# Kernel tuning notes

Measured on AMD Instinct MI355X. Metric: run time of the kernel, lower is better.

## Reference

```python
"""Two-layer hybrid streaming-encoder trunk with parallel head groups (Hymba-style).

Each layer is a single mixer sub-layer with DeepNorm post-normalisation and adaLN
conditioning:
    shift, scale, gate = Linear(silu(c))
    h  = x * (1 + scale) + shift
    p  = h @ W_in                       (one combined projection, columns split among groups)
    yA = PoolMix(a) * silu(gA)          multi-scale trailing-mean pooling, 4 channel groups
    yB = u * (W_s LN(v) + b) * silu(gB) chunked spatial gating, 4 heads, 128-position blocks
    yC = StickBreak(q, k, v) * silu(gC) stick-breaking attention, 8 heads
    x  = LayerNorm(alpha * x + gate * concat(yA, yB, yC) @ W_out)
Inputs:  x (BATCH, SEQ, D_MODEL), c (BATCH, D_MODEL), per-layer weights stacked on DEPTH.
Output:  (BATCH, SEQ, D_MODEL).
"""
import jax, jax.numpy as jnp
from jax import lax
import numpy as np

D_MODEL = 1024
BATCH = 32
SEQ = 2048
DEPTH = 2

CHUNK = 64
HEAD_DIM = 64
POOL_WIDTH = D_MODEL // 4
POOL_WINDOWS = (2, 4, 8, 16)
POOL_GROUPS = len(POOL_WINDOWS)
POOL_GROUP_DIM = POOL_WIDTH // POOL_GROUPS
SGU_WIDTH = D_MODEL // 4
SGU_HEADS = SGU_WIDTH // HEAD_DIM
SGU_BLOCK = 2 * CHUNK
SB_WIDTH = D_MODEL - POOL_WIDTH - SGU_WIDTH
SB_HEADS = SB_WIDTH // HEAD_DIM
ATTN_BLOCK = 2 * CHUNK
IN_WIDTHS = (POOL_WIDTH, POOL_WIDTH,
             SGU_WIDTH, SGU_WIDTH, SGU_WIDTH,
             SB_WIDTH, SB_WIDTH, SB_WIDTH, SB_WIDTH)
IN_WIDTH = sum(IN_WIDTHS)
DN_ALPHA = (2 * DEPTH) ** 0.25
DN_BETA = (8 * DEPTH) ** -0.25
LN_EPS = 1e-5


def _layer_norm(x, g, b):
    xf = x.astype(jnp.float32)
    mu = jnp.mean(xf, axis=-1, keepdims=True)
    var = jnp.mean(jnp.square(xf - mu), axis=-1, keepdims=True)
    y = (xf - mu) * lax.rsqrt(var + LN_EPS)
    return (y * g.astype(jnp.float32) + b.astype(jnp.float32)).astype(x.dtype)


def _pool_mixer(a, w, scale):
    """a: (B,S,POOL_WIDTH). Trailing mean over window w_g minus the token, per-group linear, per-channel scale."""
    B, S, _ = a.shape
    af = a.astype(jnp.float32)
    cs = jnp.cumsum(af, axis=1)
    pos = jnp.arange(S)
    means = []
    for g, win in enumerate(POOL_WINDOWS):
        csg = cs[..., g * POOL_GROUP_DIM:(g + 1) * POOL_GROUP_DIM]
        lag = jnp.pad(csg, ((0, 0), (win, 0), (0, 0)))[:, :S]
        cnt = jnp.minimum(pos + 1, win).astype(jnp.float32)[None, :, None]
        means.append((csg - lag) / cnt)
    mean = jnp.stack(means, axis=2)
    d = (mean - af.reshape(B, S, POOL_GROUPS, POOL_GROUP_DIM)).astype(a.dtype)
    y = jnp.einsum('bsgc,gcd->bsgd', d, w).reshape(B, S, POOL_WIDTH)
    return y * scale


def _spatial_gating(u, v, ln_g, ln_b, w_s, b_s):
    """u, v: (B,S,SGU_WIDTH). u * (W_s LN(v) + b) inside 128-position blocks, chunk-causal mask."""
    B, S, _ = u.shape
    v = _layer_norm(v, ln_g, ln_b)
    t = jnp.arange(SGU_BLOCK)
    mask = (t[None, :] // CHUNK) <= (t[:, None] // CHUNK)
    w = jnp.where(mask[None], w_s, 0.0)
    vb = v.reshape(B, S // SGU_BLOCK, SGU_BLOCK, SGU_HEADS, HEAD_DIM)
    mixed = jnp.einsum('hts,bnshd->bnthd', w, vb) + b_s.T[None, None, :, :, None]
    return u * mixed.reshape(B, S, SGU_WIDTH)


def _stick_breaking(q, k, v):
    """q,k,v: (B,S,SB_WIDTH). A[t,s] = beta[t,s] * prod_{s<j<t}(1-beta[t,j]), s<t, no softmax."""
    B, S, _ = q.shape
    q = q.reshape(B, S, SB_HEADS, HEAD_DIM).transpose(0, 2, 1, 3)
    k = k.reshape(B, S, SB_HEADS, HEAD_DIM).transpose(0, 2, 1, 3)
    v = v.reshape(B, S, SB_HEADS, HEAD_DIM).transpose(0, 2, 1, 3)
    inv_sqrt_d = HEAD_DIM ** -0.5
    outs = []
    for i in range(S // ATTN_BLOCK):
        start = i * ATTN_BLOCK
        end = start + ATTN_BLOCK
        qb = q[:, :, start:end]
        kb = k[:, :, :end]
        vb = v[:, :, :end]
        z = jnp.einsum('bhtd,bhsd->bhts', qb, kb).astype(jnp.float32) * inv_sqrt_d
        tpos = start + jnp.arange(ATTN_BLOCK)
        spos = jnp.arange(end)
        mask = spos[None, :] < tpos[:, None]
        log_beta = jax.nn.log_sigmoid(z)
        log_1m_beta = jnp.where(mask, log_beta - z, 0.0)
        later = lax.cumsum(log_1m_beta, axis=3, reverse=True) - log_1m_beta
        a = jnp.where(mask, jnp.exp(log_beta + later), 0.0)
        outs.append(jnp.einsum('bhts,bhsd->bhtd', a.astype(v.dtype), vb))
    o = jnp.concatenate(outs, axis=2)
    return o.transpose(0, 2, 1, 3).reshape(B, S, SB_WIDTH)


def setup_inputs(seed: int = 0) -> dict:
    key = jax.random.key(seed)
    ks = jax.random.split(key, 16)
    f32 = jnp.float32
    nrm = lambda k, shape, s: jax.random.normal(k, shape, f32) * s
    x = jax.random.normal(ks[0], (BATCH, SEQ, D_MODEL), f32)
    c = jax.random.normal(ks[1], (BATCH, D_MODEL), f32)
    w_in = nrm(ks[2], (DEPTH, D_MODEL, IN_WIDTH), D_MODEL ** -0.5)
    pool_w = nrm(ks[3], (DEPTH, POOL_GROUPS, POOL_GROUP_DIM, POOL_GROUP_DIM), POOL_GROUP_DIM ** -0.5)
    pool_scale = 1.0 + nrm(ks[4], (DEPTH, POOL_WIDTH), 0.05)
    sgu_ln_g = 1.0 + nrm(ks[5], (DEPTH, SGU_WIDTH), 0.02)
    sgu_ln_b = nrm(ks[6], (DEPTH, SGU_WIDTH), 0.02)
    sgu_w = nrm(ks[7], (DEPTH, SGU_HEADS, SGU_BLOCK, SGU_BLOCK), SGU_BLOCK ** -0.5)
    sgu_b = 1.0 + nrm(ks[8], (DEPTH, SGU_HEADS, SGU_BLOCK), 0.02)
    w_out = nrm(ks[9], (DEPTH, D_MODEL, D_MODEL), DN_BETA * D_MODEL ** -0.5)
    ada_w = nrm(ks[10], (DEPTH, D_MODEL, 3 * D_MODEL), D_MODEL ** -0.5)
    ada_b = nrm(ks[11], (DEPTH, 3 * D_MODEL), 0.02)
    ln_g = 1.0 + nrm(ks[12], (DEPTH, D_MODEL), 0.02)
    ln_b = nrm(ks[13], (DEPTH, D_MODEL), 0.02)
    return {"x": x, "c": c, "w_in": w_in, "pool_w": pool_w, "pool_scale": pool_scale,
            "sgu_ln_g": sgu_ln_g, "sgu_ln_b": sgu_ln_b, "sgu_w": sgu_w, "sgu_b": sgu_b,
            "w_out": w_out, "ada_w": ada_w, "ada_b": ada_b, "ln_g": ln_g, "ln_b": ln_b}


def reference(x, c, w_in, pool_w, pool_scale, sgu_ln_g, sgu_ln_b, sgu_w, sgu_b,
              w_out, ada_w, ada_b, ln_g, ln_b):
    splits = list(np.cumsum(IN_WIDTHS)[:-1])
    for l in range(DEPTH):
        mod = jax.nn.silu(c) @ ada_w[l] + ada_b[l]
        shift, scale, gate = jnp.split(mod, 3, axis=-1)
        h = x * (1.0 + scale[:, None, :]) + shift[:, None, :]
        p = h @ w_in[l]
        a, g_a, u, v_sg, g_b, q, k, v_sb, g_c = jnp.split(p, splits, axis=-1)
        y_a = _pool_mixer(a, pool_w[l], pool_scale[l]) * jax.nn.silu(g_a)
        y_b = _spatial_gating(u, v_sg, sgu_ln_g[l], sgu_ln_b[l], sgu_w[l], sgu_b[l]) * jax.nn.silu(g_b)
        y_c = _stick_breaking(q, k, v_sb) * jax.nn.silu(g_c)
        y = jnp.concatenate([y_a, y_b, y_c], axis=-1) @ w_out[l]
        x = _layer_norm(DN_ALPHA * x + gate[:, None, :] * y, ln_g[l], ln_b[l])
    return x
```

## Files before the change

kernel.hip:

```cpp
#include <hip/hip_runtime.h>
#include <hip/hip_cooperative_groups.h>
#include <cstdio>
#include <cstdint>
namespace cg = cooperative_groups;
__device__ __forceinline__ int launder_v(int x) { asm volatile("" : "+v"(x)); return x; }
__device__ __forceinline__ int launder_s(int x) { asm volatile("" : "+s"(x)); return x; }
namespace pg8 {
#define PG8_LAS __attribute__((address_space(3)))
typedef unsigned short bf16_t;
typedef short bf16x8 __attribute__((ext_vector_type(8)));
typedef float f32x4 __attribute__((ext_vector_type(4)));
typedef unsigned u32x4 __attribute__((ext_vector_type(4)));
constexpr int BM = 256, BK = 64, HALF = 128, HTB = HALF * BK * 2  , STAGE_BYTES = 8 * HTB, NXCD = 8, WGM = 8;

__host__ __device__ __forceinline__ int lds_byte(int r, int c) { const int st = (r >> 4) * 2 + (c >> 5), rr = r & 15, cc = c & 31, ob = rr * 64 + cc * 2; return st * 1024 + (ob ^ (((ob >> 9) & 1) << 5)); }
__host__ __device__ __forceinline__ void stage_rc(int b, int& R, int& C) { const int st = b / 1024, sb = b % 1024, swz = sb ^ (((sb >> 9) & 1) << 5); R = (st >> 1) * 16 + swz / 64; C = (st & 1) * 32 + (swz % 64) / 2; }
__host__ __device__ __forceinline__ int perm32(int rho) { const int n = rho >> 4, i = rho & 15; return 8 * (i >> 2) + 4 * n + (i & 3); }

struct Unit { int pm, pn; };
struct Gemm { const bf16_t* A; const bf16_t* Bt; int M, N, K; };

struct StaticOrder {
    int nM, nN, nwg, G, c;
    __host__ __device__ void init(int M, int N, int G_, int c_) { nM = M / BM; nN = N / BM; nwg = nM * nN; G = G_; c = c_; }
// ... 10 lines not shown
__device__ __forceinline__ unsigned cvt_pk_bf16(float lo, float hi) { unsigned r; asm volatile("v_cvt_pk_bf16_f32 %0, %1, %2" : "=v"(r) : "v"(lo), "v"(hi)); return r; }
template <class Epi, class Sched, bool ALIGN_EPI = false, bool SP2 = false>
__device__ __forceinline__ void gemm_phase(PG8_LAS unsigned char* lds, const Gemm g, const Sched& S, const Epi& E) {
    const int tid = launder_v(threadIdx.x), wid = __builtin_amdgcn_readfirstlane(tid >> 6), lane = tid & 63, wr = wid >> 2, wc = wid & 3, fr = lane & 15, fq = lane >> 4;
    const int K = g.K, nt = K / BK;
    unsigned voffA[2], voffB[2];
#pragma unroll
    for (int i = 0; i < 2; ++i) { int R, C; stage_rc(tid * 16 + i * 8192, R, C); const int Rb = Epi::PERM ? ((R & ~31) + perm32(R & 31)) : R;
        voffA[i] = (unsigned)(R * K + C) * 2u; voffB[i] = (unsigned)(Rb * K + C) * 2u; }
    const size_t kstep = (size_t)(BK * 2);
    const size_t hstep = (size_t)HALF * K * 2;
    const size_t tstep = 2 * hstep;
    const unsigned ldsw = (unsigned)wid * 1024u;
    const int aoff = lds_byte(wr * 64 + fr, fq * 8), boff = lds_byte(wc * 32 + fr, fq * 8);
#define PG8_SA(b, h) (((b) * 2 + (h)) * HTB)
#define PG8_SB(b, h) ((4 + (b) * 2 + (h)) * HTB)
#define PG8_STAGE(bufoff, gbase, voff) do { _Pragma("unroll") for (int _i = 0; _i < 2; ++_i) \
        __builtin_amdgcn_global_load_lds((const unsigned*)((const char*)(gbase) + (voff)[_i]), (PG8_LAS unsigned*)(lds + (bufoff) + ldsw + _i * 8192), 16, 0, 0); } while (0)
#define PG8_LDA(dst, b, h) do { _Pragma("unroll") for (int m = 0; m < 4; ++m) _Pragma("unroll") for (int k = 0; k < 2; ++k) dst[m][k] = *(const PG8_LAS bf16x8*)(lds + PG8_SA(b, h) + aoff + m * 2048 + k * 1024); } while (0)
#define PG8_LDB(dst, b, h) do { _Pragma("unroll") for (int n = 0; n < 2; ++n) _Pragma("unroll") for (int k = 0; k < 2; ++k) dst[n][k] = *(const PG8_LAS bf16x8*)(lds + PG8_SB(b, h) + boff + n * 2048 + k * 1024); } while (0)
#define PG8_MMA(ai, bj, At, Bt) do { __builtin_amdgcn_s_setprio(1); _Pragma("unroll") for (int m = 0; m < 4; ++m) _Pragma("unroll") for (int n = 0; n < 2; ++n) _Pragma("unroll") for (int k = 0; k < 2; ++k) \
        acc[ai][bj][m][n] = __builtin_amdgcn_mfma_f32_16x16x32_bf16(Bt[n][k], At[m][k], acc[ai][bj][m][n], 0, 0, 0); __builtin_amdgcn_s_setprio(0); } while (0)
#define PG8_WAIT_V(n) asm volatile("s_waitcnt vmcnt(" #n ")" ::: "memory")
#define PG8_WAIT_L(n) asm volatile("s_waitcnt lgkmcnt(" #n ")" ::: "memory")
#define PG8_BAR __builtin_amdgcn_s_barrier()
#define PG8_SCHED __builtin_amdgcn_sched_barrier(0)
    Unit cur, nxt; int ui = 0;
    if (!S.next(0, cur)) return;
    f32x4 acc[2][2][4][2];
#pragma unroll
    for (int a = 0; a < 2; ++a)
#pragma unroll
        for (int b = 0; b < 2; ++b)
#pragma unroll
            for (int m = 0; m < 4; ++m)
#pragma unroll
                for (int n = 0; n < 2; ++n) acc[a][b][m][n] = (f32x4){0.f, 0.f, 0.f, 0.f};
    bf16x8 At[4][2], B0[2][2], B1[2][2];
    const char* cA = (const char*)g.A + (size_t)cur.pm * tstep; const char* cB = (const char*)g.Bt + (size_t)cur.pn * tstep;
    S.a_ready(cur);
    if constexpr (SP2) {
        PG8_STAGE(PG8_SB(0, 0), cB, voffB); PG8_STAGE(PG8_SB(0, 1), cB + hstep, voffB); PG8_STAGE(PG8_SA(0, 0), cA, voffA); PG8_STAGE(PG8_SA(0, 1), cA + hstep, voffA);
        if (wr == 1) PG8_BAR;
        PG8_WAIT_V(2); PG8_BAR;
        PG8_STAGE(PG8_SB(1, 0), cB + kstep, voffB); PG8_STAGE(PG8_SA(1, 0), cA + kstep, voffA); PG8_STAGE(PG8_SB(1, 1), cB + hstep + kstep, voffB);
        PG8_WAIT_V(6); PG8_BAR;
    } else {
        PG8_STAGE(PG8_SB(0, 0), cB, voffB); PG8_STAGE(PG8_SA(0, 0), cA, voffA); PG8_STAGE(PG8_SB(0, 1), cB + hstep, voffB); PG8_STAGE(PG8_SA(0, 1), cA + hstep, voffA);
        if (wr == 1) PG8_BAR;
        PG8_WAIT_V(4); PG8_BAR;
        PG8_STAGE(PG8_SB(1, 0), cB + kstep, voffB); PG8_STAGE(PG8_SA(1, 0), cA + kstep, voffA); PG8_STAGE(PG8_SB(1, 1), cB + hstep + kstep, voffB);
        PG8_WAIT_V(6); PG8_BAR;
    }
    for (;;) {
        const bool has_next = S.next(ui + 1, nxt);
        const char* nA = has_next ? (const char*)g.A + (size_t)nxt.pm * tstep : cA; const char* nB = has_next ? (const char*)g.Bt + (size_t)nxt.pn * tstep : cB;
        for (int t = 0; t < nt; t += 2) {
            const bool last = (t == nt - 2);
            const char* a1 = cA + (size_t)(t + 1) * kstep;
            const char* a2 = last ? nA : cA + (size_t)(t + 2) * kstep; const char* b2 = last ? nB : cB + (size_t)(t + 2) * kstep;
            const char* a3 = a2 + kstep; const char* b3 = b2 + kstep;
            if (last && has_next) S.a_ready(nxt);
            if constexpr (SP2) {
            PG8_LDB(B0, 0, 0); PG8_LDB(B1, 0, 1); PG8_SCHED; PG8_LDA(At, 0, 0); PG8_STAGE(PG8_SA(1, 1), a1 + hstep, voffA);
            PG8_WAIT_V(8); PG8_WAIT_L(0); PG8_BAR; PG8_MMA(0, 0, At, B0); PG8_MMA(0, 1, At, B1); PG8_BAR; PG8_SCHED;
            PG8_LDA(At, 0, 1); PG8_STAGE(PG8_SB(0, 0), b2, voffB); PG8_STAGE(PG8_SB(0, 1), b2 + hstep, voffB); PG8_STAGE(PG8_SA(0, 0), a2, voffA);
            PG8_WAIT_V(8); PG8_WAIT_L(0); PG8_BAR; PG8_MMA(1, 0, At, B0); PG8_MMA(1, 1, At, B1); PG8_BAR; PG8_SCHED;
            PG8_LDB(B0, 1, 0); PG8_LDB(B1, 1, 1); PG8_SCHED; PG8_LDA(At, 1, 0); PG8_STAGE(PG8_SA(0, 1), a2 + hstep, voffA);
            PG8_WAIT_V(8); PG8_WAIT_L(0); PG8_BAR; PG8_MMA(0, 0, At, B0); PG8_MMA(0, 1, At, B1); PG8_BAR; PG8_SCHED;
            PG8_LDA(At, 1, 1); PG8_STAGE(PG8_SB(1, 0), b3, voffB); PG8_STAGE(PG8_SB(1, 1), b3 + hstep, voffB); PG8_STAGE(PG8_SA(1, 0), a3, voffA);
            PG8_WAIT_V(8); PG8_WAIT_L(0); PG8_BAR; PG8_MMA(1, 0, At, B0); PG8_MMA(1, 1, At, B1); PG8_BAR; PG8_SCHED;
            } else {
            PG8_LDB(B0, 0, 0); PG8_SCHED; PG8_LDA(At, 0, 0); PG8_STAGE(PG8_SA(1, 1), a1 + hstep, voffA);
            PG8_WAIT_L(8); PG8_BAR; PG8_WAIT_L(0); PG8_MMA(0, 0, At, B0); PG8_BAR; PG8_SCHED;
            PG8_LDB(B1, 0, 1); PG8_STAGE(PG8_SB(0, 0), b2, voffB);
            PG8_BAR; PG8_WAIT_L(0); PG8_MMA(0, 1, At, B1); PG8_BAR;
            PG8_LDA(At, 0, 1); PG8_STAGE(PG8_SA(0, 0), a2, voffA);
            PG8_BAR; PG8_WAIT_L(0); PG8_MMA(1, 0, At, B0); PG8_BAR; PG8_SCHED;
            PG8_STAGE(PG8_SB(0, 1), b2 + hstep, voffB);
            PG8_WAIT_V(6); PG8_BAR; PG8_MMA(1, 1, At, B1); PG8_BAR;
            PG8_LDB(B0, 1, 0); PG8_SCHED; PG8_LDA(At, 1, 0); PG8_STAGE(PG8_SA(0, 1), a2 + hstep, voffA);
            PG8_WAIT_L(8); PG8_BAR; PG8_WAIT_L(0); PG8_MMA(0, 0, At, B0); PG8_BAR; PG8_SCHED;
            PG8_LDB(B1, 1, 1); PG8_STAGE(PG8_SB(1, 0), b3, voffB);
            PG8_BAR; PG8_WAIT_L(0); PG8_MMA(0, 1, At, B1); PG8_BAR;
            PG8_LDA(At, 1, 1); PG8_STAGE(PG8_SA(1, 0), a3, voffA);
            PG8_BAR; PG8_WAIT_L(0); PG8_MMA(1, 0, At, B0); PG8_BAR; PG8_SCHED;
            PG8_STAGE(PG8_SB(1, 1), b3 + hstep, voffB);
            PG8_WAIT_V(6); PG8_BAR; PG8_MMA(1, 1, At, B1); PG8_BAR;
            }
        }
        if constexpr (ALIGN_EPI) { if (wr == 0) PG8_BAR; }
        if constexpr (!Epi::AFTER_DRAIN) { E(acc, cur, wr, wc, fr, fq); S.done(cur); }
        if (!has_next) break;
#pragma unroll
        for (int a = 0; a < 2; ++a)
#pragma unroll
            for (int b = 0; b < 2; ++b)
#pragma unroll
                for (int m = 0; m < 4; ++m)
#pragma unroll
                    for (int n = 0; n < 2; ++n) acc[a][b][m][n] = (f32x4){0.f, 0.f, 0.f, 0.f};
        cur = nxt; cA = nA; cB = nB; ++ui;
        if constexpr (ALIGN_EPI) { if (wr == 1) PG8_BAR; }
    }
    PG8_WAIT_V(0);
    if constexpr (!ALIGN_EPI) { if (wr == 0) PG8_BAR; }
    PG8_BAR;
    if constexpr (Epi::AFTER_DRAIN) { E.fused(acc, cur, wr, wc, fr, fq, lds, wid, lane); S.done(cur); }
#undef PG8_SA
#undef PG8_SB
#undef PG8_STAGE
#undef PG8_LDA
#undef PG8_LDB
#undef PG8_MMA
#undef PG8_WAIT_V
#undef PG8_WAIT_L
#undef PG8_BAR
#undef PG8_SCHED
}
}

#define DI __device__ __forceinline__
#define LAS __attribute__((address_space(3)))
typedef unsigned short bf16_t;
typedef short bf16x8 __attribute__((ext_vector_type(8)));
typedef float f32x4 __attribute__((ext_vector_type(4)));
typedef float f32x16 __attribute__((ext_vector_type(16)));
typedef unsigned u32x4 __attribute__((ext_vector_type(4)));
typedef unsigned u32x2 __attribute__((ext_vector_type(2)));
typedef __bf16 bf16x2_t __attribute__((ext_vector_type(2)));
typedef float f32x2_t __attribute__((ext_vector_type(2)));

constexpr int D = 1024, BATCH = 32, SEQ = 2048, MTOK = BATCH * SEQ, NIN = 3328, DEPTH = 2;
constexpr int NP = 1792;
constexpr int C_A = 0, C_GA = 256, C_U = 512, C_VS = 768, C_GB = 1024, C_GC = 1280;
constexpr size_t QKV_PAIR = (size_t)SEQ * 64;
constexpr size_t QKV_ONE = (size_t)BATCH * 8 * QKV_PAIR;
constexpr float DN_ALPHA = 1.41421356237309515f;
constexpr float LN_EPS = 1e-5f;
constexpr float LOG2E = 1.44269504088896341f;

constexpr size_t WS_WIN = 0;
constexpr size_t WS_WOUT = WS_WIN + (size_t)DEPTH * NIN * D * 2;
constexpr size_t WS_MOD = WS_WOUT + (size_t)DEPTH * D * D * 2;
constexpr size_t WS_HB = WS_MOD + (size_t)DEPTH * BATCH * 3 * D * 4;
constexpr size_t WS_P = WS_HB + (size_t)MTOK * D * 2;
constexpr size_t WS_QKV = WS_P + (size_t)MTOK * NP * 2;
constexpr size_t WS_Y = WS_QKV + 3 * QKV_ONE * 2;
constexpr size_t WS_R0 = WS_Y + (size_t)MTOK * D * 2;
constexpr size_t WS_R1 = WS_R0 + (size_t)MTOK * D * 2;
constexpr size_t WS_PSTAT = WS_R1 + (size_t)MTOK * D * 2;
constexpr size_t WS_RSTAT = WS_PSTAT + (size_t)MTOK * 16 * 2 * 4;
constexpr size_t WS_SGW = WS_RSTAT + (size_t)MTOK * 2 * 4;
constexpr size_t WS_END = WS_SGW + (size_t)DEPTH * 4 * 128 * 128 * 2;

constexpr int LDS_BYTES = 139264;
constexpr int NTHREADS = 512, NWAVES = 8;
#ifndef DUP
#define DUP 0
#endif

struct Params {
    const float *x, *c, *w_in, *pool_w, *pool_scale, *sgu_ln_g, *sgu_ln_b, *sgu_w, *sgu_b, *w_out, *ada_w, *ada_b, *ln_g, *ln_b;
    float* out; unsigned char* ws;
    int ph_lo, ph_hi;
};

DI unsigned pk2(float lo, float hi) { f32x2_t v = {lo, hi}; bf16x2_t b = __builtin_convertvector(v, bf16x2_t); return __builtin_bit_cast(unsigned, b); }
DI float bf2f(unsigned short u) { return __builtin_bit_cast(float, (unsigned)u << 16); }
DI float bflo(unsigned u) { return __builtin_bit_cast(float, u << 16); }
DI float bfhi(unsigned u) { return __builtin_bit_cast(float, u & 0xffff0000u); }
DI float silu_f(float v) { return v * __builtin_amdgcn_rcpf(1.f + __builtin_amdgcn_exp2f(-v * LOG2E)); }
DI float wave_sum(float v) {
#pragma unroll
    for (int o = 1; o < 64; o <<= 1) v += __shfl_xor(v, o);
    return v;
}
DI float swap32(float v, int hh) {
    const unsigned u = __builtin_bit_cast(unsigned, v);
    const auto rr = __builtin_amdgcn_permlane32_swap(u, u, false, false);
    return __builtin_bit_cast(float, hh ? rr[0] : rr[1]);
}
DI int crow(int i, int hh) { return (i & 3) + 8 * (i >> 2) + 4 * hh; }
#define MFMA32(a, b, c) __builtin_amdgcn_mfma_f32_32x32x16_bf16((a), (b), (c), 0, 0, 0)
#define LDS_WAIT() asm volatile("s_waitcnt lgkmcnt(0)" ::: "memory")

struct EpiP {
    static constexpr bool PERM = true, AFTER_DRAIN = false;
    bf16_t* O; bf16_t* QKV;
    DI void operator()(const pg8::f32x4 (&acc)[2][2][4][2], const pg8::Unit& u, int wr, int wc, int fr, int fq) const {
        const int row0 = u.pm * 256 + wr * 64 + fr;
        const bool qkv = (u.pn >= 5 && u.pn < 11);
        bf16_t* base; size_t rstride; int bjstride;
        if (qkv) {
            const int which = (u.pn - 5) >> 1, b = (u.pm * 256) >> 11, s0 = (u.pm * 256) & (SEQ - 1);
            base = QKV + (size_t)which * QKV_ONE + ((size_t)b * 8 + ((u.pn - 5) & 1) * 4 + (wc >> 1)) * QKV_PAIR + (size_t)(s0 + wr * 64 + fr) * 64 + (wc & 1) * 32 + 8 * fq;
            rstride = 64; bjstride = 2 * (int)QKV_PAIR;
        } else {
            const int pcol = (u.pn < 5 ? u.pn * 256 : u.pn * 256 - 1536) + wc * 32 + 8 * fq;
            base = O + (size_t)row0 * NP + pcol; rstride = NP; bjstride = 128;
        }
#pragma unroll
        for (int ai = 0; ai < 2; ++ai)
#pragma unroll
            for (int m = 0; m < 4; ++m) {
                bf16_t* rowp = base + (size_t)(ai * 128 + m * 16) * rstride;
#pragma unroll
                for (int bj = 0; bj < 2; ++bj) {
                    const pg8::f32x4 v0 = acc[ai][bj][m][0], v1 = acc[ai][bj][m][1];
                    u32x4 w; w.x = pk2(v0[0], v0[1]); w.y = pk2(v0[2], v0[3]); w.z = pk2(v1[0], v1[1]); w.w = pk2(v1[2], v1[3]);
                    *(u32x4*)(rowp + (size_t)bj * bjstride) = w;
                }
            }
    }
};
struct EpiRes {
    static constexpr bool PERM = true, AFTER_DRAIN = false;
    const float* xsrc;
    const bf16_t* rsrc;
    const float* rstat;
    const float* lng; const float* lnb;
    const float* gate;
    bf16_t* R; float* pstat;
    DI void operator()(const pg8::f32x4 (&acc)[2][2][4][2], const pg8::Unit& u, int wr, int wc, int fr, int fq) const {
        const int row0 = u.pm * 256 + wr * 64 + fr, col0 = u.pn * 256 + wc * 32 + 8 * fq;
        const int b = (u.pm * 256) >> 11;
        f32x4 ga[2][2];
#pragma unroll
        for (int bj = 0; bj < 2; ++bj)
#pragma unroll
            for (int n = 0; n < 2; ++n) ga[bj][n] = *(const f32x4*)(gate + (size_t)b * 3072 + col0 + bj * 128 + 4 * n);
#pragma unroll
        for (int ai = 0; ai < 2; ++ai)
#pragma unroll
            for (int m = 0; m < 4; ++m) {
                const int row = row0 + ai * 128 + m * 16;
                float mean = 0.f, rstd = 1.f;
                if (rsrc) { const f32x2_t st = *(const f32x2_t*)(rstat + (size_t)row * 2); mean = st.x; rstd = st.y; }
                float s = 0.f, ss = 0.f;
#pragma unroll
                for (int bj = 0; bj < 2; ++bj) {
                    const int col = col0 + bj * 128;
                    f32x4 x0, x1;
                    if (rsrc) {
                        const u32x4 rv = *(const u32x4*)(rsrc + (size_t)row * D + col);
                        x0 = (f32x4){bflo(rv.x), bfhi(rv.x), bflo(rv.y), bfhi(rv.y)}; x1 = (f32x4){bflo(rv.z), bfhi(rv.z), bflo(rv.w), bfhi(rv.w)};
                        x0 = (x0 - mean) * rstd * *(const f32x4*)(lng + col) + *(const f32x4*)(lnb + col);
                        x1 = (x1 - mean) * rstd * *(const f32x4*)(lng + col + 4) + *(const f32x4*)(lnb + col + 4);
                    } else { x0 = *(const f32x4*)(xsrc + (size_t)row * D + col); x1 = *(const f32x4*)(xsrc + (size_t)row * D + col + 4); }
                    const f32x4 v0 = x0 * DN_ALPHA + ga[bj][0] * acc[ai][bj][m][0], v1 = x1 * DN_ALPHA + ga[bj][1] * acc[ai][bj][m][1];
                    u32x4 w; w.x = pk2(v0[0], v0[1]); w.y = pk2(v0[2], v0[3]); w.z = pk2(v1[0], v1[1]); w.w = pk2(v1[2], v1[3]);
                    *(u32x4*)(R + (size_t)row * D + col) = w;
                    const float r0 = bflo(w.x), r1 = bfhi(w.x), r2 = bflo(w.y), r3 = bfhi(w.y), r4 = bflo(w.z), r5 = bfhi(w.z), r6 = bflo(w.w), r7 = bfhi(w.w);
                    s += ((r0 + r1) + (r2 + r3)) + ((r4 + r5) + (r6 + r7));
                    ss += ((r0 * r0 + r1 * r1) + (r2 * r2 + r3 * r3)) + ((r4 * r4 + r5 * r5) + (r6 * r6 + r7 * r7));
                }
                s += __shfl_xor(s, 16); ss += __shfl_xor(ss, 16);
                s += __shfl_xor(s, 32); ss += __shfl_xor(ss, 32);
                if (fq == 0) { f32x2_t o = {s, ss}; *(f32x2_t*)(pstat + ((size_t)row * 16 + u.pn * 4 + wc) * 2) = o; }
            }
    }
};

DI void transpose_item(const float* W, int K, int N, bf16_t* WT, LAS float* scr, int item, int lane) {
    const int nblk = N / 32, kb = item / nblk, nb = item % nblk, k0 = 64 * kb, n0 = 32 * nb;
#pragma unroll 8
    for (int i = 0; i < 32; ++i) { const int kk = 2 * i + (lane >> 5); scr[kk * 33 + (lane & 31)] = W[(size_t)(k0 + kk) * N + n0 + (lane & 31)]; }
    LDS_WAIT();
    const int c = lane & 7;
#pragma unroll
    for (int j = 0; j < 4; ++j) {
        const int n = (lane >> 3) + 8 * j; const LAS float* s = scr + (8 * c) * 33 + n;
        u32x4 o; o.x = pk2(s[0 * 33], s[1 * 33]); o.y = pk2(s[2 * 33], s[3 * 33]); o.z = pk2(s[4 * 33], s[5 * 33]); o.w = pk2(s[6 * 33], s[7 * 33]);
        *(u32x4*)(WT + (size_t)(n0 + n) * K + k0 + 8 * c) = o;
    }
    LDS_WAIT();
}

DI void phase0(const Params& P, LAS unsigned char* lds, int tid, int lane, int wave) {
    tid = launder_v(tid); lane = launder_v(lane); wave = launder_s(wave);
    bf16_t* win_t = (bf16_t*)(P.ws + WS_WIN); bf16_t* wout_t = (bf16_t*)(P.ws + WS_WOUT); float* mod = (float*)(P.ws + WS_MOD);
    for (int i = blockIdx.x * NTHREADS + tid; i < DEPTH * 4 * 128 * 128 / 8; i += gridDim.x * NTHREADS) {
        const f32x4 w0 = *(const f32x4*)(P.sgu_w + (size_t)i * 8), w1 = *(const f32x4*)(P.sgu_w + (size_t)i * 8 + 4);
        u32x4 o; o.x = pk2(w0[0], w0[1]); o.y = pk2(w0[2], w0[3]); o.z = pk2(w1[0], w1[1]); o.w = pk2(w1[2], w1[3]);
        *(u32x4*)(P.ws + WS_SGW + (size_t)i * 16) = o;
    }
    {
        LAS float* scr = (LAS float*)(lds + wave * 16384);
        const int gw = blockIdx.x * NWAVES + wave, NGW = gridDim.x * NWAVES;
        constexpr int I_IN = (D / 64) * (NIN / 32), I_OUT = (D / 64) * (D / 32);
        for (int it = gw; it < DEPTH * (I_IN + I_OUT); it += NGW) {
            const int l = it / (I_IN + I_OUT); int r = it % (I_IN + I_OUT);
            if (r < I_IN) transpose_item(P.w_in + (size_t)l * D * NIN, D, NIN, win_t + (size_t)l * NIN * D, scr, r, lane);
            else transpose_item(P.w_out + (size_t)l * D * D, D, D, wout_t + (size_t)l * D * D, scr, r - I_IN, lane);
        }
    }
    __syncthreads();
    LAS float* sc = (LAS float*)lds;
    for (int item = blockIdx.x; item < DEPTH * 96; item += gridDim.x) {
        const int l = item / 96, j0 = (item % 96) * 32;
        for (int e = tid; e < BATCH * D; e += NTHREADS) { const int b = e >> 10, k = e & 1023; sc[k * 32 + b] = silu_f(P.c[e]); }
        __syncthreads();
        const int j = tid & 31, ks = tid >> 5;
        float acc[32];
#pragma unroll
        for (int b = 0; b < 32; ++b) acc[b] = 0.f;
        const float* wp = P.ada_w + ((size_t)l * D + ks * 64) * 3072 + j0 + j;
#pragma unroll 2
        for (int kk = 0; kk < 64; ++kk) {
            const float w = wp[(size_t)kk * 3072];
            const LAS f32x4* s4 = (const LAS f32x4*)(sc + (ks * 64 + kk) * 32);
#pragma unroll
            for (int q = 0; q < 8; ++q) { const f32x4 v = s4[q]; acc[4 * q] += v[0] * w; acc[4 * q + 1] += v[1] * w; acc[4 * q + 2] += v[2] * w; acc[4 * q + 3] += v[3] * w; }
        }
        __syncthreads();
        LAS float* red = (LAS float*)lds;
#pragma unroll
        for (int b = 0; b < 32; ++b) red[(ks * 32 + b) * 32 + j] = acc[b];
        __syncthreads();
#pragma unroll
        for (int o2 = 0; o2 < 2; ++o2) {
            const int o = tid + o2 * NTHREADS, b = o >> 5, jj = o & 31;
            float s = P.ada_b[l * 3072 + j0 + jj];
#pragma unroll
            for (int q = 0; q < 16; ++q) s += red[(q * 32 + b) * 32 + jj];
            mod[((size_t)l * BATCH + b) * 3072 + j0 + jj] = s;
        }
        __syncthreads();
    }
}

template <int MODE>
DI void row_pass(const Params& P, int lane, int wave) {
    lane = launder_v(lane); wave = launder_s(wave);
    const int gw = blockIdx.x * NWAVES + wave, NGW = gridDim.x * NWAVES;
    const float* mod = (const float*)(P.ws + WS_MOD) + (MODE == 1 ? (size_t)BATCH * 3072 : 0);
    const float* pstat = (const float*)(P.ws + WS_PSTAT);
    float* rstat = (float*)(P.ws + WS_RSTAT);
// ... 279 lines not shown
#pragma unroll
    for (int i = 0; i < 16; ++i) z[i] = 0.f;
#pragma unroll
    for (int s = 0; s < 4; ++s) { const bf16x8 kf = *(const LAS bf16x8*)(wl + frd + s * 32); z = MFMA32(kf, qf[s], z); }
    float l1m[16], lbv[16];
#pragma unroll
    for (int i = 0; i < 16; ++i) {
        const float t = z[i] * CZ;
        const float e = __builtin_amdgcn_exp2f(-fabsf(t));
        const float sp = fmaxf(t, 0.f) + __builtin_amdgcn_logf(1.f + e);
        l1m[i] = -sp; lbv[i] = t - sp;
    }
    if (diag) {
#pragma unroll
        for (int i = 0; i < 16; ++i) if (crow(i, hh) >= r) { l1m[i] = 0.f; lbv[i] = -__builtin_inff(); }
    }
    float gs[4], og[4];
#pragma unroll
    for (int q = 0; q < 4; ++q) { gs[q] = (l1m[4 * q] + l1m[4 * q + 1]) + (l1m[4 * q + 2] + l1m[4 * q + 3]); og[q] = swap32(gs[q], hh); }
    float suf = carry;
    float a[16];
#pragma unroll
    for (int q = 3; q >= 0; --q) {
        float lat = suf + (hh == 0 ? og[q] : 0.f);
        a[4 * q + 3] = __builtin_amdgcn_exp2f(lbv[4 * q + 3] + lat); lat += l1m[4 * q + 3];
        a[4 * q + 2] = __builtin_amdgcn_exp2f(lbv[4 * q + 2] + lat); lat += l1m[4 * q + 2];
        a[4 * q + 1] = __builtin_amdgcn_exp2f(lbv[4 * q + 1] + lat); lat += l1m[4 * q + 1];
        a[4 * q] = __builtin_amdgcn_exp2f(lbv[4 * q] + lat);
        suf += gs[q] + og[q];
    }
    carry = suf;
    u32x4 pa0, pa1;
    pa0.x = pk2(a[0], a[1]); pa0.y = pk2(a[2], a[3]); pa0.z = pk2(a[4], a[5]); pa0.w = pk2(a[6], a[7]);
    pa1.x = pk2(a[8], a[9]); pa1.y = pk2(a[10], a[11]); pa1.z = pk2(a[12], a[13]); pa1.w = pk2(a[14], a[15]);
    bf16x8 vf[2][2];
#pragma unroll
    for (int s = 0; s < 2; ++s)
#pragma unroll
        for (int db = 0; db < 2; ++db) {
            const v4i16_t lo = lds_tr16(wl + trbase + db * 2048 + (16 * s) * 64), hi = lds_tr16(wl + trbase + db * 2048 + (16 * s + 8) * 64);
            vf[s][db] = __builtin_shufflevector(lo, hi, 0, 1, 2, 3, 4, 5, 6, 7);
        }
    o0 = MFMA32(__builtin_bit_cast(bf16x8, pa0), vf[0][0], o0);
    o0 = MFMA32(__builtin_bit_cast(bf16x8, pa1), vf[1][0], o0);
    o1 = MFMA32(__builtin_bit_cast(bf16x8, pa0), vf[0][1], o1);
    o1 = MFMA32(__builtin_bit_cast(bf16x8, pa1), vf[1][1], o1);
    return __ballot(carry > -160.f) == 0ull;
}
DI void attn_store(const f32x16& o0, const f32x16& o1, LAS float* ost, int lane, const bf16_t* gp  , bf16_t* yp  ) {
    const int r = lane & 31, hh = lane >> 5;
    u32x4 gt[4];
#pragma unroll
    for (int it = 0; it < 4; ++it) gt[it] = *(const u32x4*)(gp + (size_t)it * 8 * NP);
#pragma unroll
    for (int i = 0; i < 16; ++i) { ost[crow(i, hh) * OST_PITCH + r] = o0[i]; ost[crow(i, hh) * OST_PITCH + 32 + r] = o1[i]; }
#pragma unroll
    for (int it = 0; it < 4; ++it) {
        const LAS float* op = ost + ((lane >> 3) + 8 * it) * OST_PITCH + (lane & 7) * 8;
        const f32x4 a = *(const LAS f32x4*)op, bq = *(const LAS f32x4*)(op + 4);
        const u32x4 g = gt[it];
        u32x4 w;
        w.x = pk2(a[0] * silu_f(bflo(g.x)), a[1] * silu_f(bfhi(g.x)));
        w.y = pk2(a[2] * silu_f(bflo(g.y)), a[3] * silu_f(bfhi(g.y)));
        w.z = pk2(bq[0] * silu_f(bflo(g.z)), bq[1] * silu_f(bfhi(g.z)));
        w.w = pk2(bq[2] * silu_f(bflo(g.w)), bq[3] * silu_f(bfhi(g.w)));
        *(u32x4*)(yp + (size_t)it * 8 * D) = w;
    }
}
DI void attn_wave(const Params& P, int gw, int NGW, int lane, LAS unsigned char* wl) {
    const bf16_t* p = (const bf16_t*)(P.ws + WS_P); bf16_t* Y = (bf16_t*)(P.ws + WS_Y);
    constexpr int NU = BATCH * 8 * 32;
    const int r = lane & 31, hh = lane >> 5;
    LAS float* ost = (LAS float*)wl;
    const int klds = (lane >> 3) * KT_PITCH + (lane & 7) * 16;
    const int vlds = VT_OFF + ((lane & 7) >> 2) * 2048 + (lane >> 3) * 64 + (lane & 3) * 16;
    const int frd = r * KT_PITCH + hh * 16;
    const int trbase = VT_OFF + (4 * hh + ((lane & 15) >> 2)) * 64 + ((lane >> 4) & 1) * 32 + (lane & 3) * 8;
    const bf16_t* qb = (const bf16_t*)(P.ws + WS_QKV); const bf16_t* kbuf = qb + QKV_ONE; const bf16_t* vbuf = qb + 2 * QKV_ONE;
    for (int unit = gw; unit < NU; unit += NGW) {
        const int j = unit & 31, pair = unit >> 5, h = pair & 7, b = pair >> 3;
        const size_t pairoff = (size_t)pair * QKV_PAIR + (size_t)lane * 8;
        const bf16_t* kp0 = kbuf + pairoff; const bf16_t* vp0 = vbuf + pairoff;
        const int qtB = 2 * j + 1, qtA = 2 * j;
        u32x4 kn[4], vn[4];
        bf16x8 qfA[4], qfB[4];
        {
            u32x4 qa[4], qv[4];
#pragma unroll
            for (int it = 0; it < 4; ++it) qa[it] = *(const u32x4*)(qb + pairoff + (size_t)qtA * 2048 + it * 512);
#pragma unroll
            for (int it = 0; it < 4; ++it) qv[it] = *(const u32x4*)(qb + pairoff + (size_t)qtB * 2048 + it * 512);
#pragma unroll
            for (int it = 0; it < 4; ++it) kn[it] = *(const u32x4*)(kp0 + (size_t)qtB * 2048 + it * 512);
#pragma unroll
            for (int it = 0; it < 4; ++it) vn[it] = *(const u32x4*)(vp0 + (size_t)qtB * 2048 + it * 512);
#pragma unroll
            for (int it = 0; it < 4; ++it) *(LAS u32x4*)(wl + klds + it * 8 * KT_PITCH) = qa[it];
#pragma unroll
            for (int s = 0; s < 4; ++s) qfA[s] = *(const LAS bf16x8*)(wl + frd + s * 32);
#pragma unroll
            for (int it = 0; it < 4; ++it) *(LAS u32x4*)(wl + klds + it * 8 * KT_PITCH) = qv[it];
#pragma unroll
            for (int s = 0; s < 4; ++s) qfB[s] = *(const LAS bf16x8*)(wl + frd + s * 32);
        }
        f32x16 oA0, oA1, oB0, oB1;
#pragma unroll
        for (int i = 0; i < 16; ++i) { oA0[i] = 0.f; oA1[i] = 0.f; oB0[i] = 0.f; oB1[i] = 0.f; }
        float carryA = 0.f, carryB = 0.f;
        bool doneA = false, doneB = false;
        for (int kb = qtB; kb >= 0; --kb) {
#pragma unroll
            for (int it = 0; it < 4; ++it) *(LAS u32x4*)(wl + klds + it * 8 * KT_PITCH) = kn[it];
#pragma unroll
            for (int it = 0; it < 4; ++it) *(LAS u32x4*)(wl + vlds + it * 512) = vn[it];
            if (kb > 0) {
                const size_t o = (size_t)(kb - 1) * 2048;
#pragma unroll
                for (int it = 0; it < 4; ++it) kn[it] = *(const u32x4*)(kp0 + o + it * 512);
#pragma unroll
                for (int it = 0; it < 4; ++it) vn[it] = *(const u32x4*)(vp0 + o + it * 512);
            }
            if (!doneB) doneB = attn_tile(qfB, oB0, oB1, carryB, kb == qtB, wl, frd, trbase, r, hh);
            if (kb <= qtA && !doneA) doneA = attn_tile(qfA, oA0, oA1, carryA, kb == qtA, wl, frd, trbase, r, hh);
            if (doneA && doneB) break;
        }
        const size_t tokb = (size_t)b * SEQ;
        const bf16_t* gp = p + (tokb + qtA * 32 + (lane >> 3)) * NP + C_GC + h * 64 + (lane & 7) * 8;
        bf16_t* yp = Y + (tokb + qtA * 32 + (lane >> 3)) * D + 512 + h * 64 + (lane & 7) * 8;
        attn_store(oA0, oA1, ost, lane, gp, yp);
        attn_store(oB0, oB1, ost, lane, gp + (size_t)32 * NP, yp + (size_t)32 * D);
    }
}

DI void mixers(const Params& P, int l, LAS unsigned char* lds, int lane, int wave) {
    lane = launder_v(lane); wave = launder_s(wave);
    const int gw = blockIdx.x * NWAVES + wave, NGW = gridDim.x * NWAVES;
#ifndef MXMASK
#define MXMASK 7
#endif
    for (int rep = 0; rep < ((DUP & 4) ? 2 : 1); ++rep)
    if (MXMASK & 1) for (int unit = blockIdx.x; unit < BATCH * 16; unit += gridDim.x) sgu_unit(P, l, unit, lds, launder_v(threadIdx.x), lane, wave);
    for (int rep = 0; rep < ((DUP & 8) ? 2 : 1); ++rep)
    if (MXMASK & 2) pool_wave(P, l, gw, NGW, lane, lds + wave * 16384);
    for (int rep = 0; rep < ((DUP & 16) ? 2 : 1); ++rep)
    if (MXMASK & 4) attn_wave(P, gw, NGW, lane, lds + wave * 16384);
}

__global__ void __launch_bounds__(NTHREADS, 2) fwd_mega(Params P) {
    extern __shared__ __attribute__((aligned(16))) unsigned char lds_raw[];
    LAS unsigned char* lds = (LAS unsigned char*)lds_raw;
    cg::grid_group grid = cg::this_grid();
    const int tid = threadIdx.x, lane = tid & 63, wave = __builtin_amdgcn_readfirstlane(tid >> 6);
    const int lo = P.ph_lo, hi = P.ph_hi;
#ifndef PHMASK
#define PHMASK 0x3ff
#endif
#define IN(k) (((PHMASK >> (k)) & 1) && lo <= (k) && (k) < hi)
#define SEAM(k) do { if (IN(k) && IN((k) + 1)) grid.sync(); } while (0)
    bf16_t* hb = (bf16_t*)(P.ws + WS_HB); bf16_t* pbuf = (bf16_t*)(P.ws + WS_P); bf16_t* ybuf = (bf16_t*)(P.ws + WS_Y);
    const bf16_t* win_t = (const bf16_t*)(P.ws + WS_WIN); const bf16_t* wout_t = (const bf16_t*)(P.ws + WS_WOUT);
    const float* mod = (const float*)(P.ws + WS_MOD);

    if (IN(0)) for (int rep = 0; rep < ((DUP & 64) ? 2 : 1); ++rep) phase0(P, lds, tid, lane, wave);
    SEAM(0);
    if (IN(1)) for (int rep = 0; rep < ((DUP & 32) ? 2 : 1); ++rep) row_pass<0>(P, lane, wave);
    SEAM(1);
#pragma unroll 1
    for (int l = 0; l < DEPTH; ++l) {
        const int pb = 2 + 4 * l;
        if (IN(pb)) for (int rep = 0; rep < ((DUP & 1) ? 2 : 1); ++rep) {
            pg8::Gemm g{hb, win_t + (size_t)l * NIN * D, MTOK, NIN, D}; pg8::StaticOrder S; S.init(MTOK, NIN, (int)gridDim.x, (int)blockIdx.x);
            EpiP E{pbuf, (bf16_t*)(P.ws + WS_QKV)};
            pg8::gemm_phase<EpiP, pg8::StaticOrder, true, true>(lds, g, S, E);
        }
        SEAM(pb);
        if (IN(pb + 1)) mixers(P, l, lds, lane, wave);
        SEAM(pb + 1);
        if (IN(pb + 2)) for (int rep = 0; rep < ((DUP & 2) ? 2 : 1); ++rep) {
            pg8::Gemm g{ybuf, wout_t + (size_t)l * D * D, MTOK, D, D}; pg8::StaticOrder S; S.init(MTOK, D, (int)gridDim.x, (int)blockIdx.x);
            EpiRes E{P.x, l == 0 ? nullptr : (const bf16_t*)(P.ws + WS_R0), (const float*)(P.ws + WS_RSTAT), P.ln_g, P.ln_b,
                     mod + (size_t)l * BATCH * 3072 + 2048, (bf16_t*)(P.ws + (l == 0 ? WS_R0 : WS_R1)), (float*)(P.ws + WS_PSTAT)};
            pg8::gemm_phase<EpiRes, pg8::StaticOrder, true, true>(lds, g, S, E);
        }
        SEAM(pb + 2);
        if (IN(pb + 3)) { if (l == 0) { for (int rep = 0; rep < ((DUP & 32) ? 2 : 1); ++rep) row_pass<1>(P, lane, wave); } else row_pass<2>(P, lane, wave); }
        SEAM(pb + 3);
    }
#undef IN
#undef SEAM
}

#ifndef N_LAUNCH_PER_PHASE
#define N_LAUNCH_PER_PHASE 0
#endif
extern "C" void kernel_launch(void* const* d_in, const int* in_sizes, int n_in, void* d_out, int out_size, void* d_ws, size_t ws_size, hipStream_t stream) {
    static int grid = 0;
    if (grid == 0) {
        if (n_in != 14 || out_size != MTOK * D || ws_size < WS_END) { fprintf(stderr, "kernel_launch: unexpected shapes (n_in %d out %d ws %zu need %zu)\n", n_in, out_size, ws_size, (size_t)WS_END); grid = -1; return; }
        int dev = 0, cus = 0, per_cu = 0;
        hipGetDevice(&dev);
        hipDeviceGetAttribute(&cus, hipDeviceAttributeMultiprocessorCount, dev);
        if (hipFuncSetAttribute((const void*)fwd_mega, hipFuncAttributeMaxDynamicSharedMemorySize, LDS_BYTES) != hipSuccess) { fprintf(stderr, "kernel_launch: hipFuncSetAttribute failed\n"); grid = -1; return; }
        if (hipOccupancyMaxActiveBlocksPerMultiprocessor(&per_cu, (const void*)fwd_mega, NTHREADS, LDS_BYTES) != hipSuccess || per_cu < 1) { fprintf(stderr, "kernel_launch: occupancy query says %d\n", per_cu); per_cu = 1; }
        (void)hipGetLastError();
        grid = cus * 1;
        if (grid != 256) fprintf(stderr, "kernel_launch: note: grid %d\n", grid);
    }
    if (grid < 0) return;
    Params p{};
    p.x = (const float*)d_in[0]; p.c = (const float*)d_in[1]; p.w_in = (const float*)d_in[2]; p.pool_w = (const float*)d_in[3]; p.pool_scale = (const float*)d_in[4];
    p.sgu_ln_g = (const float*)d_in[5]; p.sgu_ln_b = (const float*)d_in[6]; p.sgu_w = (const float*)d_in[7]; p.sgu_b = (const float*)d_in[8]; p.w_out = (const float*)d_in[9];
    p.ada_w = (const float*)d_in[10]; p.ada_b = (const float*)d_in[11]; p.ln_g = (const float*)d_in[12]; p.ln_b = (const float*)d_in[13];
    p.out = (float*)d_out; p.ws = (unsigned char*)d_ws;
#if N_LAUNCH_PER_PHASE
    for (int ph = 0; ph < 10; ++ph) {
        p.ph_lo = ph; p.ph_hi = ph + 1;
        hipLaunchKernelGGL(fwd_mega, dim3(grid), dim3(NTHREADS), LDS_BYTES, stream, p);
    }
#else
    p.ph_lo = 0; p.ph_hi = 10;
    void* args[] = {&p};
    hipError_t e = hipLaunchCooperativeKernel((const void*)fwd_mega, dim3(grid), dim3(NTHREADS), args, LDS_BYTES, stream);
    if (e != hipSuccess) fprintf(stderr, "kernel_launch: cooperative launch failed: %s (grid %d)\n", hipGetErrorString(e), grid);
#endif
}
```

Before: 2.196 ms.

## Replace cooperative grid syncs with hierarchical per-XCD atomic barrier

Adds a custom two-level grid barrier: blocks first arrive on a counter for their own XCD, then one block per XCD arrives on a global counter, and the release flows back through per-XCD generation words. It replaces cg grid.sync at every phase seam except the first, which is kept to make sure all blocks have registered their XCD counts. The aim is to cut grid-wide synchronisation latency by reducing cross-die atomic contention. In exchange it adds a memset of the barrier words before each launch, spin loops with a timeout fallback, and a reliance on correct acquire/release fences for memory visibility.

```diff
diff --git a/kernel.hip b/kernel.hip
--- a/kernel.hip
+++ b/kernel.hip
@@ -186,7 +186,8 @@
 constexpr size_t WS_PSTAT = WS_R1 + (size_t)MTOK * D * 2;
 constexpr size_t WS_RSTAT = WS_PSTAT + (size_t)MTOK * 16 * 2 * 4;
 constexpr size_t WS_SGW = WS_RSTAT + (size_t)MTOK * 2 * 4;
-constexpr size_t WS_END = WS_SGW + (size_t)DEPTH * 4 * 128 * 128 * 2;
+constexpr size_t WS_BAR = WS_SGW + (size_t)DEPTH * 4 * 128 * 128 * 2;
+constexpr size_t WS_END = WS_BAR + 16384;
 
 constexpr int LDS_BYTES = 139264;
 constexpr int NTHREADS = 512, NWAVES = 8;
@@ -218,6 +219,74 @@
 DI int crow(int i, int hh) { return (i & 3) + 8 * (i >> 2) + 4 * hh; }
 #define MFMA32(a, b, c) __builtin_amdgcn_mfma_f32_32x32x16_bf16((a), (b), (c), 0, 0, 0)
 #define LDS_WAIT() asm volatile("s_waitcnt lgkmcnt(0)" ::: "memory")
+
+#define XB_TMO      128
+#define XB_XCNT(j)  (256  + 64 * (j))
+#define XB_XSUB(j)  (1280 + 64 * (j))
+#define XB_XGEN(j)  (2304 + 64 * (j))
+#define XB_TOP      3328
+#define XB_TOPGEN   3392
+#define XCD_BAR_WORDS 3456
+#define XB_SPIN_CAP (1u << 18)
+
+__device__ __forceinline__ unsigned xb_ld(unsigned* p)              { return __hip_atomic_load(p, __ATOMIC_RELAXED, __HIP_MEMORY_SCOPE_AGENT); }
+__device__ __forceinline__ unsigned xb_add(unsigned* p, unsigned v) { return __hip_atomic_fetch_add(p, v, __ATOMIC_RELAXED, __HIP_MEMORY_SCOPE_AGENT); }
+__device__ __forceinline__ unsigned xb_xcc_id() { return (unsigned)__builtin_amdgcn_s_getreg((3 << 11) | 20) & 0xFu; }
+#define XB_SPIN(cond, bar) do { unsigned _sp = 0; while (cond) { __builtin_amdgcn_s_sleep(1); \
+    if ((++_sp & 255u) == 0u) { if (xb_ld(&(bar)[XB_TMO])) break; if (_sp > XB_SPIN_CAP) { atomicAdd(&(bar)[XB_TMO], 1u); break; } } } } while (0)
+
+struct XcdBarrier {
+    unsigned* bar; unsigned x;
+    volatile LAS unsigned* st;
+};
+
+__device__ __forceinline__ XcdBarrier xcd_barrier_post(unsigned* bar, volatile LAS unsigned* st) {
+    XcdBarrier b; b.bar = bar; b.x = xb_xcc_id(); b.st = st;
+    if (threadIdx.x == 0) (void)xb_add(&bar[XB_XCNT(b.x)], 1u);
+    return b;
+}
+__device__ __forceinline__ void xcd_barrier_complete(unsigned* bar, unsigned x, unsigned& nloc, unsigned& nx) {
+    const unsigned G = gridDim.x * gridDim.y * gridDim.z;
+    unsigned sum, cnt, mine, sp = 0u;
+    for (;;) {
+        sum = 0u; cnt = 0u; mine = 0u;
+#pragma unroll
+        for (unsigned j = 0; j < 16; ++j) { const unsigned c = xb_ld(&bar[XB_XCNT(j)]); sum += c; cnt += (c > 0u) ? 1u : 0u; mine = (j == x) ? c : mine; }
+        if (sum == G) break;
+        __builtin_amdgcn_s_sleep(1);
+        if ((++sp & 255u) == 0u) { if (xb_ld(&bar[XB_TMO])) break; if (sp > XB_SPIN_CAP) { atomicAdd(&bar[XB_TMO], 1u); break; } }
+    }
+    nloc = mine > 0u ? mine : 1u; nx = cnt > 0u ? cnt : 1u;
+}
+
+__device__ __forceinline__ void xcd_barrier(const XcdBarrier& b) {
+    asm volatile("s_waitcnt vmcnt(0)" ::: "memory");
+    __syncthreads();
+    if (threadIdx.x == 0) {
+        unsigned* bar = b.bar;
+        __builtin_amdgcn_s_waitcnt(0);
+        unsigned nloc = b.st[0], nx = b.st[1];
+        if (nloc == 0u) { xcd_barrier_complete(bar, b.x, nloc, nx); b.st[0] = nloc; b.st[1] = nx; }
+        const unsigned old = xb_add(&bar[XB_XSUB(b.x)], 1u);
+        const unsigned gen = old / nloc;
+        if (old + 1u == (gen + 1u) * nloc) {
+            __builtin_amdgcn_fence(__ATOMIC_RELEASE, "agent");
+            asm volatile("s_waitcnt vmcnt(0)" ::: "memory");
+            const unsigned og = xb_add(&bar[XB_TOP], 1u);
+            const unsigned tg = og / nx;
+            if (og + 1u == (tg + 1u) * nx) xb_add(&bar[XB_TOPGEN], 1u);
+            else XB_SPIN(xb_ld(&bar[XB_TOPGEN]) == tg, bar);
+            __builtin_amdgcn_fence(__ATOMIC_ACQUIRE, "agent");
+            xb_add(&bar[XB_XGEN(b.x)], 1u);
+            asm volatile("s_waitcnt vmcnt(0)" ::: "memory");
+        } else {
+            XB_SPIN(xb_ld(&bar[XB_XGEN(b.x)]) == gen, bar);
+            __builtin_amdgcn_fence(__ATOMIC_ACQUIRE, "agent");
+            asm volatile("s_waitcnt vmcnt(0)" ::: "memory");
+        }
+    }
+    __syncthreads();
+}
 
 struct EpiP {
     static constexpr bool PERM = true, AFTER_DRAIN = false;
@@ -803,11 +872,15 @@
     cg::grid_group grid = cg::this_grid();
     const int tid = threadIdx.x, lane = tid & 63, wave = __builtin_amdgcn_readfirstlane(tid >> 6);
     const int lo = P.ph_lo, hi = P.ph_hi;
+    volatile LAS unsigned* bst = (volatile LAS unsigned*)(lds + LDS_BYTES - 4096);
+    if (tid < 2) bst[tid] = 0u;
+    __syncthreads();
+    const XcdBarrier xbar = xcd_barrier_post((unsigned*)(P.ws + WS_BAR), bst);
 #ifndef PHMASK
 #define PHMASK 0x3ff
 #endif
 #define IN(k) (((PHMASK >> (k)) & 1) && lo <= (k) && (k) < hi)
-#define SEAM(k) do { if (IN(k) && IN((k) + 1)) grid.sync(); } while (0)
+#define SEAM(k) do { if (IN(k) && IN((k) + 1)) { if ((k) == 0) grid.sync(); else xcd_barrier(xbar); } } while (0)
     bf16_t* hb = (bf16_t*)(P.ws + WS_HB); bf16_t* pbuf = (bf16_t*)(P.ws + WS_P); bf16_t* ybuf = (bf16_t*)(P.ws + WS_Y);
     const bf16_t* win_t = (const bf16_t*)(P.ws + WS_WIN); const bf16_t* wout_t = (const bf16_t*)(P.ws + WS_WOUT);
     const float* mod = (const float*)(P.ws + WS_MOD);
@@ -870,6 +943,7 @@
     }
 #else
     p.ph_lo = 0; p.ph_hi = 10;
+    if (hipMemsetAsync((char*)d_ws + WS_BAR, 0, 16384, stream) != hipSuccess) { fprintf(stderr, "kernel_launch: hipMemsetAsync of the barrier words failed\n"); return; }
     void* args[] = {&p};
     hipError_t e = hipLaunchCooperativeKernel((const void*)fwd_mega, dim3(grid), dim3(NTHREADS), args, LDS_BYTES, stream);
     if (e != hipSuccess) fprintf(stderr, "kernel_launch: cooperative launch failed: %s (grid %d)\n", hipGetErrorString(e), grid);
```

New measurement: 2.041 ms. 1.08x faster.
